# Performance work log

Hardware: AMD Instinct MI355X
Metric: run time of the kernel (lower is better)

Reference implementation:

```python
import math
import jax, jax.numpy as jnp
from jax import lax

D_MODEL = 1024
BATCH = 8
SEQ = 8192
DEPTH = 2

GRID_W = 64
CTX_LEN = 256
MIX_WIDTH = D_MODEL
F_WIDTH = D_MODEL // 4
F_GROUPS = 4
F_GROUP_DIM = F_WIDTH // F_GROUPS
ATT_WIDTH = D_MODEL // 2
ATT_HEADS = 4
V_DIM = ATT_WIDTH // ATT_HEADS
QK_DIM = V_DIM // 2
ATT_SCALE = QK_DIM ** -0.5
Q_BLOCK = 128
ROPE_HALF = QK_DIM // 2
ROPE_FREQS = ROPE_HALF // 2
ROPE_BASE = 10000.0
LRU_WIDTH = D_MODEL // 4
LRU_BLOCKS = 4
LRU_BLOCK_DIM = LRU_WIDTH // LRU_BLOCKS
LRU_C = 8.0
CONV_W = 4
CONV_LEFT = (CONV_W - 1) // 2
Q_OFF = F_WIDTH
K_OFF = Q_OFF + ATT_HEADS * 2 * QK_DIM
V_OFF = K_OFF + ATT_HEADS * 2 * QK_DIM
Y_OFF = V_OFF + ATT_WIDTH
R_OFF = Y_OFF + LRU_WIDTH
IN_WIDTH = R_OFF + LRU_WIDTH
N_GROUPS = 4
EXPERTS_PER_GROUP = 8
N_EXPERTS = N_GROUPS * EXPERTS_PER_GROUP
TOP_K = 2
D_EXPERT = D_MODEL // 2
MOE_BLOCK = 256
N_MOD = 6
EPS = 1e-6


def _rms(x, g):
    xf = x.astype(jnp.float32)
    y = xf * lax.rsqrt(jnp.mean(xf * xf, axis=-1, keepdims=True) + EPS)
    return (y * g.astype(jnp.float32)).astype(x.dtype)


def _modulation(cond, w, b):
    m = jax.nn.silu(cond) @ w + b
    return [m[:, None, i * D_MODEL:(i + 1) * D_MODEL] for i in range(N_MOD)]


def _adaln(x, g, shift, scale):
    return _rms(x, g) * (1 + scale) + shift


def _fourier_mix(u):
    B, T, _ = u.shape
    z = u.astype(jnp.float32).reshape(B, T, F_GROUPS, F_GROUP_DIM)
    y = jnp.fft.fft2(z, axes=(1, 3), norm='ortho').real
    return y.reshape(B, T, F_WIDTH).astype(u.dtype)


def _rope_axis(x, ang):
    cos = jnp.cos(ang)[None, :, None, None, :]
    sin = jnp.sin(ang)[None, :, None, None, :]
    x1, x2 = x[..., :ROPE_FREQS], x[..., ROPE_FREQS:]
    return jnp.concatenate([x1 * cos - x2 * sin, x2 * cos + x1 * sin], axis=-1)


def _rope2d(x, ang_row, ang_col):
    y = jnp.concatenate([_rope_axis(x[..., :ROPE_HALF], ang_row),
                         _rope_axis(x[..., ROPE_HALF:], ang_col)], axis=-1)
    return y.astype(x.dtype)


def _diff_attend(q, k, v, lam):
    s = jnp.einsum('bqhmd,bkhmd->bhmqk', q, k).astype(jnp.float32) * ATT_SCALE
    p = jax.nn.softmax(s, axis=-1)
    a = p[:, :, 0] - lam * p[:, :, 1]
    return jnp.einsum('bhqk,bkhd->bqhd', a.astype(v.dtype), v)


def _diff_head_out(o, subln_g, lam_init):
    B, T = o.shape[0], o.shape[1]
    return (_rms(o, subln_g) * (1 - lam_init)).reshape(B, T, ATT_WIDTH)


def _dwconv_centred(x, w, b):
    T = x.shape[1]
    xp = jnp.pad(x, ((0, 0), (CONV_LEFT, CONV_W - 1 - CONV_LEFT), (0, 0)))
    out = b
    for k in range(CONV_W):
        out = out + xp[:, k:k + T] * w[k]
    return out


def _rglru_coeffs(xr, w_a, b_a, w_x, b_x, lam):
    B, T, _ = xr.shape
    xg = xr.reshape(B, T, LRU_BLOCKS, LRU_BLOCK_DIM)
    r = jax.nn.sigmoid(jnp.einsum('btgi,gio->btgo', xg, w_a).reshape(B, T, LRU_WIDTH) + b_a)
    i = jax.nn.sigmoid(jnp.einsum('btgi,gio->btgo', xg, w_x).reshape(B, T, LRU_WIDTH) + b_x)
    log_a = -LRU_C * r.astype(jnp.float32) * jax.nn.softplus(-lam.astype(jnp.float32))
    a = jnp.exp(log_a)
    bt = jnp.sqrt(-jnp.expm1(2.0 * log_a)) * (i * xr).astype(jnp.float32)
    return a, bt


def _scan_combine(left, right):
    a_l, b_l = left
    a_r, b_r = right
    return a_l * a_r, a_r * b_l + b_r


def _linear_scan(a, b, h0, reverse):
    if h0 is not None:
        idx = -1 if reverse else 0
        b = b.at[:, idx].add(a[:, idx] * h0)
    _, h = lax.associative_scan(_scan_combine, (a, b), reverse=reverse, axis=1)
    return h


def _mixer(hx, hc, p, lam_init, need_ctx):
    B, S, _ = hx.shape
    ux = hx @ p['w_in']
    uc = hc @ p['w_in']

    def split_qkv(u):
        T = u.shape[1]
        q = _rms(u[..., Q_OFF:K_OFF].reshape(B, T, ATT_HEADS, 2, QK_DIM), p['q_norm_g'])
        k = _rms(u[..., K_OFF:V_OFF].reshape(B, T, ATT_HEADS, 2, QK_DIM), p['k_norm_g'])
        v = u[..., V_OFF:Y_OFF].reshape(B, T, ATT_HEADS, V_DIM)
        return q, k, v

    qx, kx, vx = split_qkv(ux)
    qc, kc, vc = split_qkv(uc)
    rows_n = S // GRID_W
    row = jnp.repeat(jnp.arange(rows_n, dtype=jnp.float32), GRID_W)
    col = jnp.tile(jnp.arange(GRID_W, dtype=jnp.float32), rows_n)
    freqs = ROPE_BASE ** (-jnp.arange(ROPE_FREQS, dtype=jnp.float32) / ROPE_FREQS)
    ang_r = row[:, None] * freqs
    ang_c = col[:, None] * freqs
    qx = _rope2d(qx, ang_r, ang_c)
    kx = _rope2d(kx, ang_r, ang_c)
    lam = (jnp.exp(jnp.sum(p['lq1'] * p['lk1']).astype(jnp.float32))
           - jnp.exp(jnp.sum(p['lq2'] * p['lk2']).astype(jnp.float32)) + lam_init)
    k_all = jnp.concatenate([kc, kx], axis=1)
    v_all = jnp.concatenate([vc, vx], axis=1)
    nb = S // Q_BLOCK
    qb = qx.reshape(B, nb, Q_BLOCK, ATT_HEADS, 2, QK_DIM).transpose(1, 0, 2, 3, 4, 5)
    ob = lax.map(lambda qq: _diff_attend(qq, k_all, v_all, lam), qb)
    att_x = _diff_head_out(ob.transpose(1, 0, 2, 3, 4).reshape(B, S, ATT_HEADS, V_DIM),
                           p['subln_g'], lam_init)

    def coeffs(xr, d):
        return _rglru_coeffs(xr, p['gate_a_w'][d], p['gate_a_b'][d], p['gate_x_w'][d],
                             p['gate_x_b'][d], p['lru_lambda'][d])

    xr_c = _dwconv_centred(uc[..., R_OFF:], p['conv_w'], p['conv_b'])
    xr_x = _dwconv_centred(ux[..., R_OFF:], p['conv_w'], p['conv_b'])
    a, bt = coeffs(xr_c, 0)
    hc_f = _linear_scan(a, bt, None, False)
    a, bt = coeffs(xr_c, 1)
    hc_b = _linear_scan(a, bt, None, True)
    a, bt = coeffs(xr_x, 0)
    hx_f = _linear_scan(a, bt, hc_f[:, -1], False)
    a, bt = coeffs(xr_x, 1)
    hx_b = _linear_scan(a, bt, hc_b[:, 0], True)
    rec_x = (jax.nn.gelu(ux[..., Y_OFF:R_OFF]).astype(jnp.float32) * (hx_f + hx_b)).astype(hx.dtype)

    y_x = jnp.concatenate([_fourier_mix(ux[..., :F_WIDTH]), att_x, rec_x], axis=-1) @ p['w_out']
    if not need_ctx:
        return y_x, None
    att_c = _diff_head_out(_diff_attend(qc, kc, vc, lam), p['subln_g'], lam_init)
    rec_c = (jax.nn.gelu(uc[..., Y_OFF:R_OFF]).astype(jnp.float32) * (hc_f + hc_b)).astype(hc.dtype)
    y_c = jnp.concatenate([_fourier_mix(uc[..., :F_WIDTH]), att_c, rec_c], axis=-1) @ p['w_out']
    return y_x, y_c


def _hier_moe(xt, w_group, b_group, w_router, b_router, w1, w3, w2):
    N, D = xt.shape
    gp = jax.nn.softmax((xt @ w_group).astype(jnp.float32) + b_group, axis=-1)
    g_idx = jnp.argmax(gp, axis=-1).astype(jnp.int32)
    p_g = jnp.take_along_axis(gp, g_idx[:, None], axis=1)
    el = (xt @ w_router).astype(jnp.float32) + b_router
    cols = g_idx[:, None] * EXPERTS_PER_GROUP + jnp.arange(EXPERTS_PER_GROUP, dtype=jnp.int32)[None]
    el_g = jnp.take_along_axis(el, cols, axis=1)
    top_v, top_i = lax.top_k(el_g, TOP_K)
    wts = jax.nn.softmax(top_v, axis=-1) * p_g
    eid = g_idx[:, None] * EXPERTS_PER_GROUP + top_i.astype(jnp.int32)

    A = N * TOP_K
    eid_f = eid.reshape(A)
    tok_f = jnp.repeat(jnp.arange(N, dtype=jnp.int32), TOP_K)
    w_f = wts.reshape(A)
    order = jnp.argsort(eid_f)
    se, st, sw = eid_f[order], tok_f[order], w_f[order]
    counts = jnp.zeros((N_EXPERTS,), jnp.int32).at[eid_f].add(1)
    starts = jnp.cumsum(counts) - counts
    padded = (counts + MOE_BLOCK - 1) // MOE_BLOCK * MOE_BLOCK
    pends = jnp.cumsum(padded)
    pstarts = pends - padded
    dest = pstarts[se] + jnp.arange(A, dtype=jnp.int32) - starts[se]
    n_blocks = -(-A // MOE_BLOCK) + N_EXPERTS
    P = n_blocks * MOE_BLOCK
    slot_tok = jnp.full((P,), N, jnp.int32).at[dest].set(st)
    slot_w = jnp.zeros((P,), jnp.float32).at[dest].set(sw)
    block_exp = jnp.minimum(jnp.searchsorted(pends, jnp.arange(n_blocks, dtype=jnp.int32) * MOE_BLOCK,
                                             side='right'), N_EXPERTS - 1).astype(jnp.int32)
    xpad = jnp.concatenate([xt, jnp.zeros((1, D), xt.dtype)], axis=0)

    def body(acc, blk):
        e, toks, ws = blk
        xb = xpad[toks]
        hb = jax.nn.silu(xb @ w1[e]) * (xb @ w3[e])
        yb = (hb @ w2[e]) * ws[:, None].astype(xb.dtype)
        return acc.at[toks].add(yb), None

    acc, _ = lax.scan(body, jnp.zeros((N + 1, D), xt.dtype),
                      (block_exp, slot_tok.reshape(n_blocks, MOE_BLOCK), slot_w.reshape(n_blocks, MOE_BLOCK)))
    return acc[:N]


def setup_inputs(seed: int = 0) -> dict:
    key = jax.random.key(seed)
    ks = jax.random.split(key, 32)
    L, D = DEPTH, D_MODEL

    def nrm(k, shape, s):
        return jax.random.normal(k, shape, jnp.float32) * s

    u = jax.random.uniform(ks[22], (L, 2, LRU_WIDTH), jnp.float32, minval=0.9, maxval=0.999)
    s_lru = u ** (1.0 / LRU_C)
    return {
        'x': nrm(ks[0], (BATCH, SEQ, D), 1.0),
        'c': nrm(ks[1], (BATCH, D), 1.0),
        'ctx': nrm(ks[2], (BATCH, CTX_LEN, D), 1.0),
        'c_ctx': nrm(ks[3], (D,), 1.0),
        'w_mod': nrm(ks[4], (L, D, N_MOD * D), 0.5 * D ** -0.5),
        'b_mod': nrm(ks[5], (L, N_MOD * D), 0.01),
        'norm1_g': 1.0 + nrm(ks[6], (L, D), 0.02),
        'norm2_g': 1.0 + nrm(ks[7], (L, D), 0.02),
        'w_in': nrm(ks[8], (L, D, IN_WIDTH), D ** -0.5),
        'q_norm_g': 1.0 + nrm(ks[9], (L, QK_DIM), 0.02),
        'k_norm_g': 1.0 + nrm(ks[10], (L, QK_DIM), 0.02),
        'lambda_q1': nrm(ks[11], (L, QK_DIM), 0.1),
        'lambda_k1': nrm(ks[12], (L, QK_DIM), 0.1),
        'lambda_q2': nrm(ks[13], (L, QK_DIM), 0.1),
        'lambda_k2': nrm(ks[14], (L, QK_DIM), 0.1),
        'subln_g': 1.0 + nrm(ks[15], (L, V_DIM), 0.02),
        'conv_w': nrm(ks[16], (L, CONV_W, LRU_WIDTH), CONV_W ** -0.5),
        'conv_b': nrm(ks[17], (L, LRU_WIDTH), 0.01),
        'gate_a_w': nrm(ks[18], (L, 2, LRU_BLOCKS, LRU_BLOCK_DIM, LRU_BLOCK_DIM), LRU_BLOCK_DIM ** -0.5),
        'gate_a_b': nrm(ks[19], (L, 2, LRU_WIDTH), 0.01),
        'gate_x_w': nrm(ks[20], (L, 2, LRU_BLOCKS, LRU_BLOCK_DIM, LRU_BLOCK_DIM), LRU_BLOCK_DIM ** -0.5),
        'gate_x_b': nrm(ks[21], (L, 2, LRU_WIDTH), 0.01),
        'lru_lambda': jnp.log(s_lru) - jnp.log1p(-s_lru),
        'w_out': nrm(ks[23], (L, MIX_WIDTH, D), MIX_WIDTH ** -0.5),
        'w_group': nrm(ks[24], (L, D, N_GROUPS), D ** -0.5),
        'b_group': nrm(ks[25], (L, N_GROUPS), 0.01),
# ... rest of the reference not shown
```

## Files before the change

kernel.hip:

```cpp
#include <hip/hip_runtime.h>
#include <hip/hip_cooperative_groups.h>
#include <cstdio>
namespace cg = cooperative_groups;

typedef _Float16 half_t;
typedef _Float16 h8 __attribute__((ext_vector_type(8)));
typedef _Float16 h4 __attribute__((ext_vector_type(4)));
typedef __fp16 fp16x2 __attribute__((ext_vector_type(2)));
typedef unsigned u4 __attribute__((ext_vector_type(4)));
typedef float f4 __attribute__((ext_vector_type(4)));
typedef float f16v __attribute__((ext_vector_type(16)));
#define DI __device__ __forceinline__
__device__ __forceinline__ int tid_opaque() { int t = threadIdx.x; asm volatile("" : "+v"(t)); return t; }
#define TIDX tid_opaque()

constexpr int D = 1024, NB_ = 8, SEQ = 8192, CL = 256;
constexpr int TC = NB_ * CL;
constexpr int TX = NB_ * SEQ;
constexpr int TA = TC + TX;
constexpr int KV = CL + SEQ;
constexpr int NIN = 2560;
constexpr int LCAP = 2 * TA;
constexpr float EPS = 1e-6f;

struct Params {
  const float *x, *c, *ctx, *c_ctx, *w_mod, *b_mod, *norm1_g, *norm2_g, *w_in, *q_norm_g, *k_norm_g, *lq1, *lk1, *lq2, *lk2,
      *subln_g, *conv_w, *conv_b, *gate_a_w, *gate_a_b, *gate_x_w, *gate_x_b, *lru_lambda, *w_out, *w_group, *b_group,
      *w_router, *b_router, *w1, *w3, *w2;
  float* out; char* ws;
  half_t *WtIn, *WtOut, *Wt1, *Wt3, *Wt2;
  float* mod; float2* rope; float2* tw; half_t *DA, *DB, *DC; float* consts; int* cnt; int* qctr; float* tokW; int* list;
  float* xcbuf; half_t* WrH;
  half_t *hx, *mix, *q, *kall, *vT, *QF, *gy, *rr; float2* lsum; float* lcar; half_t* GA; half_t *H, *yA;
};


constexpr size_t al256(size_t x) { return (x + 255) & ~(size_t)255; }
constexpr size_t O_WtIn = 0;
constexpr size_t O_WtOut = O_WtIn + al256((size_t)2 * NIN * 1024 * 2);
constexpr size_t O_Wt1 = O_WtOut + al256((size_t)2 * 1024 * 1024 * 2);
constexpr size_t O_Wt3 = O_Wt1 + al256((size_t)64 * 524288 * 2);
constexpr size_t O_Wt2 = O_Wt3 + al256((size_t)64 * 524288 * 2);
constexpr size_t O_mod = O_Wt2 + al256((size_t)64 * 524288 * 2);
constexpr size_t O_rope = O_mod + al256((size_t)2 * 9 * 6144 * 4);
constexpr size_t O_tw = O_rope + al256(128 * 16 * 8);
constexpr size_t O_DA = O_tw + al256(8192 * 8);
constexpr size_t O_DB = O_DA + al256(16384 * 2);
constexpr size_t O_DC = O_DB + al256(32768 * 2);
constexpr size_t O_consts = O_DC + al256(131072 * 2);
constexpr size_t O_cnt = O_consts + 256;
constexpr size_t O_qctr = O_cnt + 256;
constexpr size_t O_bar = O_qctr + 256;
constexpr size_t O_tokW = O_bar + 256;
constexpr size_t O_list = O_tokW + al256((size_t)2 * TA * 4);
constexpr size_t O_xcbuf = O_list + al256((size_t)32 * LCAP * 4);
constexpr size_t O_WrT = O_xcbuf + al256((size_t)TC * D * 4);
constexpr size_t O_hx = O_WrT + al256((size_t)2 * 2 * 48 * 1024 * 2);
constexpr size_t O_mix = O_hx + al256((size_t)TA * D * 2);
constexpr size_t O_regB = O_mix + al256((size_t)TA * D * 2);
constexpr size_t O_q = O_regB;
constexpr size_t O_kall = O_q + al256((size_t)TA * 512 * 2);
constexpr size_t O_vT = O_kall + al256((size_t)NB_ * KV * 512 * 2);
constexpr size_t O_QF = O_vT + al256((size_t)NB_ * 4 * 128 * KV * 2);
constexpr size_t O_gy = O_QF + al256((size_t)TA * 512 * 2);
constexpr size_t O_rr = O_gy + al256((size_t)TA * 256 * 2);
constexpr size_t O_lsum = O_rr + al256((size_t)TA * 256 * 2);
constexpr size_t O_lcar = O_lsum + al256((size_t)16 * 132 * 256 * 8);
constexpr size_t O_GA = O_lcar + al256((size_t)16 * 132 * 256 * 4);
constexpr size_t O_mixer_end = O_GA + al256((size_t)NB_ * 64 * 256 * 256 * 2);
constexpr size_t O_H = O_regB;
constexpr size_t O_yA = O_H + al256((size_t)(2 * TA + 32 * 256) * 512 * 2);
constexpr size_t O_moe_end = O_yA + al256((size_t)2 * TA * D * 2);
constexpr size_t WS_NEED = O_mixer_end > O_moe_end ? O_mixer_end : O_moe_end;
DI void bind_ws(Params& P) {
  char* w = P.ws;
  P.WtIn = (half_t*)(w + O_WtIn); P.WtOut = (half_t*)(w + O_WtOut); P.Wt1 = (half_t*)(w + O_Wt1); P.Wt3 = (half_t*)(w + O_Wt3); P.Wt2 = (half_t*)(w + O_Wt2);
  P.mod = (float*)(w + O_mod); P.rope = (float2*)(w + O_rope); P.tw = (float2*)(w + O_tw); P.DA = (half_t*)(w + O_DA); P.DB = (half_t*)(w + O_DB); P.DC = (half_t*)(w + O_DC);
  P.consts = (float*)(w + O_consts); P.cnt = (int*)(w + O_cnt); P.qctr = (int*)(w + O_qctr); P.tokW = (float*)(w + O_tokW); P.list = (int*)(w + O_list);
  P.xcbuf = (float*)(w + O_xcbuf); P.WrH = (half_t*)(w + O_WrT); P.hx = (half_t*)(w + O_hx); P.mix = (half_t*)(w + O_mix);
  P.q = (half_t*)(w + O_q); P.kall = (half_t*)(w + O_kall); P.vT = (half_t*)(w + O_vT); P.QF = (half_t*)(w + O_QF); P.gy = (half_t*)(w + O_gy); P.rr = (half_t*)(w + O_rr);
  P.lsum = (float2*)(w + O_lsum); P.lcar = (float*)(w + O_lcar); P.GA = (half_t*)(w + O_GA); P.H = (half_t*)(w + O_H); P.yA = (half_t*)(w + O_yA);
}
DI float shx(float v, int o) { int ln = TIDX & 63; return __builtin_bit_cast(float, __builtin_amdgcn_ds_bpermute((ln ^ o) << 2, __builtin_bit_cast(int, v))); }
DI float shi(float v, int idx) { return __builtin_bit_cast(float, __builtin_amdgcn_ds_bpermute(idx << 2, __builtin_bit_cast(int, v))); }
DI float wave_sum(float v) {
#pragma unroll
  for (int o = 32; o; o >>= 1) v += shx(v, o);
  return v;
}
DI void glds16(const void* g, void* l) {
  __builtin_amdgcn_global_load_lds((const unsigned*)g, (unsigned*)l, 16, 0, 0);
}
DI void wait_vm0() { asm volatile("s_waitcnt vmcnt(0)" ::: "memory"); }
DI f4 mfma16(h8 a, h8 b, f4 c) { return __builtin_amdgcn_mfma_f32_16x16x32_f16(a, b, c, 0, 0, 0); }
DI f16v mfma32(h8 a, h8 b, f16v c) { return __builtin_amdgcn_mfma_f32_32x32x16_f16(a, b, c, 0, 0, 0); }
DI unsigned pk2(float a, float b) { fp16x2 r = __builtin_amdgcn_cvt_pkrtz(a, b); return __builtin_bit_cast(unsigned, r); }
DI float sigmoidf_(float x) { return 1.f / (1.f + __expf(-x)); }
DI float gelu_tanh(float x) {
  float u = 0.7978845608028654f * (x + 0.044715f * x * x * x);
  float e = __expf(2.f * u);
  float t = 1.f - 2.f / (e + 1.f);
  return 0.5f * x * (1.f + t);
}
DI int row_mod(int r) { return r < TC ? 8 : ((r - TC) >> 13); }

DI void transpose_tile(const float* src, int lds_, half_t* dst, int ldd, float* tile) {
  const int tid = TIDX, n = tid & 63, kq = tid >> 6;
#pragma unroll 4
  for (int i = 0; i < 16; i++) { int k = i * 4 + kq; tile[k * 65 + n] = src[(size_t)k * lds_ + n]; }
  __syncthreads();
#pragma unroll 4
  for (int i = 0; i < 16; i++) { int nn = i * 4 + kq; dst[(size_t)nn * ldd + n] = (half_t)tile[n * 65 + nn]; }
  __syncthreads();
}

DI void phase0(const Params& P, char* smem) {
  float* tile = (float*)smem;
  const int tid = TIDX;
  constexpr int NT = 26112, NF = 128, NM = 192, NX = 6;
  for (int t = blockIdx.x; t < NT + NF + NM + NX; t += gridDim.x) {
    if (t < NT) {
      const float* src; half_t* dst; int lds_, ldd;
      if (t < 1024) {
        int l = t / 512, r = t % 512, kt = r / 32, nt = r % 32;
        src = P.w_in + (size_t)l * 1024 * 2304 + (size_t)kt * 64 * 2304 + 256 + nt * 64; lds_ = 2304;
        dst = P.WtIn + (size_t)l * NIN * 1024 + (size_t)(512 + nt * 64) * 1024 + kt * 64; ldd = 1024;
      } else if (t < 1536) {
        int u = t - 1024, l = u / 256, r = u % 256, kt = r / 16, nt = r % 16;
        src = P.w_out + (size_t)l * 1048576 + (size_t)kt * 64 * 1024 + nt * 64; lds_ = 1024;
        dst = P.WtOut + (size_t)l * 1048576 + (size_t)nt * 64 * 1024 + kt * 64; ldd = 1024;
      } else if (t < 1536 + 16384) {
        int u = t - 1536; const float* w = P.w1; half_t* o = P.Wt1;
        if (u >= 8192) { u -= 8192; w = P.w3; o = P.Wt3; }
        int le = u / 128, r = u % 128, kt = r / 8, nt = r % 8;
        src = w + (size_t)le * 524288 + (size_t)kt * 64 * 512 + nt * 64; lds_ = 512;
        dst = o + (size_t)le * 524288 + (size_t)nt * 64 * 1024 + kt * 64; ldd = 1024;
      } else {
        int u = t - 1536 - 16384, le = u / 128, r = u % 128, kt = r / 16, nt = r % 16;
        src = P.w2 + (size_t)le * 524288 + (size_t)kt * 64 * 1024 + nt * 64; lds_ = 1024;
        dst = P.Wt2 + (size_t)le * 524288 + (size_t)nt * 64 * 512 + kt * 64; ldd = 512;
      }
      transpose_tile(src, lds_, dst, ldd, tile);
    } else if (t < NT + NF) {
      int f = t - NT, l = f / 64, r = f % 64, kt = r / 4, g = r % 4;
      float* cst = tile + 64 * 65; float* snt = cst + 64;
      const float* src = P.w_in + (size_t)l * 1024 * 2304 + (size_t)kt * 64 * 2304 + g * 64;
      { int n = tid & 63, kq = tid >> 6;
        for (int i = 0; i < 16; i++) { int k = i * 4 + kq; tile[k * 65 + n] = src[(size_t)k * 2304 + n]; } }
      if (tid < 64) { float s, c; sincospif((float)tid / 32.f, &s, &c); cst[tid] = c; snt[tid] = s; }
      __syncthreads();
      int k = tid & 63, jq = tid >> 6;
      half_t* o = P.WtIn + (size_t)l * NIN * 1024 + kt * 64 + k;
      for (int jj = 0; jj < 16; jj++) {
        int j = jq * 16 + jj; float ac = 0.f, as = 0.f;
        for (int c = 0; c < 64; c++) { float v = tile[k * 65 + c]; int idx = (c * j) & 63; ac += v * cst[idx]; as += v * snt[idx]; }
        o[(size_t)(g * 64 + j) * 1024] = (half_t)(ac * 0.125f);
        o[(size_t)(256 + g * 64 + j) * 1024] = (half_t)(-as * 0.125f);
      }
      __syncthreads();
    } else if (t < NT + NF + NM) {
      int mi = t - NT - NF, l = mi / 96, col0 = (mi % 96) * 64;
      float* scond = tile; float* red = tile + 9216;
      for (int idx = tid; idx < 9216; idx += 256) {
        int n = idx >> 10, k = idx & 1023; float v = n < 8 ? P.c[n * 1024 + k] : P.c_ctx[k];
        scond[idx] = v / (1.f + expf(-v));
      }
      __syncthreads();
      int col = tid & 63, kq = tid >> 6; float acc[9];
#pragma unroll
      for (int n = 0; n < 9; n++) acc[n] = 0.f;
      const float* w = P.w_mod + ((size_t)l * 1024 + kq * 256) * 6144 + col0 + col;
#pragma unroll 4
      for (int k = 0; k < 256; k++) {
        float wv = w[(size_t)k * 6144];
#pragma unroll
        for (int n = 0; n < 9; n++) acc[n] += scond[n * 1024 + kq * 256 + k] * wv;
      }
#pragma unroll
      for (int n = 0; n < 9; n++) red[(kq * 9 + n) * 64 + col] = acc[n];
      __syncthreads();
      for (int idx = tid; idx < 576; idx += 256) {
        int n = idx / 64, cc = idx % 64;
        float s = red[(0 * 9 + n) * 64 + cc] + red[(1 * 9 + n) * 64 + cc] + red[(2 * 9 + n) * 64 + cc] + red[(3 * 9 + n) * 64 + cc];
        P.mod[(size_t)(l * 9 + n) * 6144 + col0 + cc] = s + P.b_mod[l * 6144 + col0 + cc];
      }
      __syncthreads();
    } else {
      int m = t - NT - NF - NM;
      if (m == 0) {
        for (int idx = tid; idx < 128 * 16; idx += 256) {
          int pos = idx >> 4, i = idx & 15; float f = powf(10000.f, -(float)i / 16.f); float ang = (float)pos * f;
          float s, c; sincosf(ang, &s, &c); P.rope[idx] = make_float2(c, s);
        }
      } else if (m == 1) {
        for (int j = tid; j < 8192; j += 256) { float s, c; sincospif((float)j / 4096.f, &s, &c); P.tw[j] = make_float2(c, s); }
      } else if (m == 2) {
        for (int idx = tid; idx < 16384; idx += 256) {
          int mm = idx >> 7, k = idx & 127, part = mm >> 6, f1 = mm & 63, pp = k >> 6, a = k & 63;
          float s, c; sincospif((float)((a * f1) & 63) / 32.f, &s, &c);
          float v = part == 0 ? (pp == 0 ? c : s) : (pp == 0 ? -s : c);
          P.DA[idx] = (half_t)(v * 0.125f);
        }
      } else if (m == 3) {
        for (int idx = tid; idx < 32768; idx += 256) {
          int mm = idx >> 8, k = idx & 255, part = k >> 7, bb = k & 127;
          float s, c; sincospif((float)((bb * mm) & 127) / 64.f, &s, &c);
          P.DB[idx] = (half_t)((part == 0 ? c : s) * 0.08838834764831845f);
        }
      } else if (m == 4) {
        for (int idx = tid; idx < 131072; idx += 256) {
          int mm = idx >> 9, k = idx & 511, part = k >> 8, tt = k & 255;
          float s, c; sincospif((float)((tt * mm) & 255) / 128.f, &s, &c);
          P.DC[idx] = (half_t)((part == 0 ? c : s) * 0.0625f);
        }
      } else {
        for (int idx = tid; idx < 2 * 48 * 1024; idx += 256) {
          int l = idx / 49152, r = idx % 49152, col = r >> 10, k = r & 1023;
          float w = col < 4 ? P.w_group[((size_t)l * 1024 + k) * 4 + col] : (col < 36 ? P.w_router[((size_t)l * 1024 + k) * 32 + col - 4] : 0.f);
          half_t hi = (half_t)w, lo = (half_t)(w - (float)hi);
          P.WrH[(size_t)(l * 2) * 49152 + r] = hi; P.WrH[(size_t)(l * 2 + 1) * 49152 + r] = lo;
        }
        if (tid < 2) {
          int l = tid; float s1 = 0.f, s2 = 0.f, mq = 0.f, mk = 0.f;
          for (int i = 0; i < 64; i++) {
            s1 += P.lq1[l * 64 + i] * P.lk1[l * 64 + i]; s2 += P.lq2[l * 64 + i] * P.lk2[l * 64 + i];
            mq = fmaxf(mq, fabsf(P.q_norm_g[l * 64 + i])); mk = fmaxf(mk, fabsf(P.k_norm_g[l * 64 + i]));
          }
          float lam_init = 0.8f - 0.6f * expf(-0.3f * (float)l);
          P.consts[l * 4 + 0] = expf(s1) - expf(s2) + lam_init;
          P.consts[l * 4 + 1] = 8.f * mq * mk * 1.4426950408889634f * 1.002f - 15.f;
          P.consts[l * 4 + 2] = lam_init;
        }
        if (tid < 64) P.cnt[tid] = 0;
        if (tid < 64) P.qctr[tid] = 0;
      }
    }
  }
}

DI void row1_phase(const Params& P, int combine_l, int norm_l, int r_begin) {
  const int lane = TIDX & 63, gw = blockIdx.x * 4 + (TIDX >> 6), nw = gridDim.x * 4;
  for (int r = r_begin + gw; r < TA; r += nw) {
    const int n = row_mod(r);
    float v[16];
    if (combine_l < 0) {
      const float* src = r < TC ? P.ctx + (size_t)r * D : P.x + (size_t)(r - TC) * D;
#pragma unroll
      for (int i = 0; i < 4; i++) { float4 t = *(const float4*)(src + i * 256 + lane * 4); v[i*4] = t.x; v[i*4+1] = t.y; v[i*4+2] = t.z; v[i*4+3] = t.w; }
    } else {
      float* xm = r < TC ? P.xcbuf + (size_t)r * D : P.out + (size_t)(r - TC) * D;
      const float* g2 = P.mod + (size_t)(combine_l * 9 + n) * 6144 + 5 * 1024;
      const half_t* y0 = P.yA + (size_t)(2 * r) * D; const half_t* y1 = y0 + D;
#pragma unroll
      for (int i = 0; i < 4; i++) {
        int c = i * 256 + lane * 4;
// ... 623 lines not shown
  for (int t = 0; t < ntile; t++) {
    wait_vm0();
    raw_barrier();
    if (t + 1 < ntile) issue(t + 1);
    const unsigned cur = sbase + (t % 3) * 32768;
    h8 kfa[8], kfb[8];
#pragma unroll
    for (int st = 0; st < 4; st++) {
      kfa[st] = lds128(cur + koff[0] + (((st * 2 + hh) ^ ksw) << 4));
      kfa[4 + st] = lds128(cur + koff[0] + (((8 + st * 2 + hh) ^ ksw) << 4));
    }
#pragma unroll
    for (int st = 0; st < 4; st++) {
      kfb[st] = lds128(cur + koff[1] + (((st * 2 + hh) ^ ksw) << 4));
      kfb[4 + st] = lds128(cur + koff[1] + (((8 + st * 2 + hh) ^ ksw) << 4));
    }
    WAIT_LGKM(8);
#pragma unroll
    for (int i = 0; i < 8; i++) tie(kfa[i]);
    half_step(kfa, cur, 0);
    WAIT_LGKM(0);
#pragma unroll
    for (int i = 0; i < 8; i++) tie(kfb[i]);
    half_step(kfb, cur, 1);
  }
  {
    h8 vf[8];
#pragma unroll
    for (int sp = 0; sp < 2; sp++)
#pragma unroll
      for (int dt = 0; dt < 4; dt++) vf[sp * 4 + dt] = lds128(pendV + voff[dt] + (((pendkt * 4 + sp * 2 + hh) ^ vsw) << 4));
    WAIT_LGKM(0);
#pragma unroll
    for (int i = 0; i < 8; i++) tie(vf[i]);
#pragma unroll
    for (int sp = 0; sp < 2; sp++)
#pragma unroll
      for (int dt = 0; dt < 4; dt++) { o0[dt] = mfma32(vf[sp * 4 + dt], pp0[sp], o0[dt]); o1[dt] = mfma32(vf[sp * 4 + dt], pp1[sp], o1[dt]); }
  }
  raw_barrier();
  ls0 += shx(ls0, 32); ls1 += shx(ls1, 32);
  const float i0 = 1.f / ls0, i1 = lam / ls1;
  float ss = 0.f;
#pragma unroll
  for (int dt = 0; dt < 4; dt++)
#pragma unroll
    for (int i = 0; i < 16; i++) { float v = o0[dt][i] * i0 - o1[dt][i] * i1; o0[dt][i] = v; ss += v * v; }
  ss += shx(ss, 32);
  const float mult = rsqrtf(ss * (1.f / 128.f) + EPS) * (1.f - lam_init);
  const float* sg = P.subln_g + l * 128;
  half_t* dst = P.mix + (size_t)myrow * D + 256 + head * 128;
#pragma unroll
  for (int dt = 0; dt < 4; dt++)
#pragma unroll
    for (int g = 0; g < 4; g++) {
      const int d0 = dt * 32 + 8 * g + 4 * hh;
      float4 gv = *(const float4*)(sg + d0);
      h4 o; o[0] = (half_t)(o0[dt][4*g] * mult * gv.x); o[1] = (half_t)(o0[dt][4*g+1] * mult * gv.y);
      o[2] = (half_t)(o0[dt][4*g+2] * mult * gv.z); o[3] = (half_t)(o0[dt][4*g+3] * mult * gv.w);
      *(h4*)(dst + d0) = o;
    }
}

DI int swz128(int row, int colh) { return row * 128 + ((((colh >> 3)) ^ ((row >> 1) & 7)) << 4) + (colh & 7) * 2; }
DI void lru_load_w(const Params& P, int l, int g, char* Wt) {
  const int tid = TIDX;
  for (int dg = 0; dg < 4; dg++) {
    const int dir = dg >> 1;
    const float* w = ((dg & 1) ? P.gate_x_w : P.gate_a_w) + ((size_t)((l * 2 + dir) * 4 + g)) * 4096;
    for (int idx = tid; idx < 4096; idx += 256) { int i = idx >> 6, o = idx & 63; *(half_t*)(Wt + dg * 8192 + swz128(o, i)) = (half_t)w[idx]; }
  }
}
DI void lru_tile(const Params& P, int l, int b, int tile, int g, char* smem, bool final) {
  const int tid = TIDX, lane = tid & 63, wave = tid >> 6, fr = lane & 15, fq = lane >> 4;
  char* Wt = smem;
  char* xr16 = smem + 32768;
  float2* ab = (float2*)(smem + 40960);
  half_t* raw = (half_t*)(smem + 40960);
  float2* subst = (float2*)(smem + 73728);
  const int ch = tid & 63, tq = tid >> 6, gc = g * 64 + ch;
  const int T = tile < 4 ? CL : SEQ;
  const int t0 = tile < 4 ? tile * 64 : (tile - 4) * 64;
  const int rowbase = tile < 4 ? b * CL : TC + b * SEQ;
  __syncthreads();
  for (int idx = tid; idx < 67 * 8; idx += 256) {
    int row = idx >> 3, c = idx & 7, tt = t0 - 1 + row;
    h8 v = {0, 0, 0, 0, 0, 0, 0, 0};
    if (tt >= 0 && tt < T) v = *(const h8*)(P.rr + (size_t)(rowbase + tt) * 256 + g * 64 + c * 8);
    *(h8*)(raw + row * 64 + c * 8) = v;
  }
  float gyv[16];
  if (final) {
#pragma unroll
    for (int e = 0; e < 16; e++) gyv[e] = (float)P.gy[(size_t)(rowbase + t0 + tq * 16 + e) * 256 + gc];
  }
  const float cw0 = P.conv_w[(l * 4 + 0) * 256 + gc], cw1 = P.conv_w[(l * 4 + 1) * 256 + gc], cw2 = P.conv_w[(l * 4 + 2) * 256 + gc],
              cw3 = P.conv_w[(l * 4 + 3) * 256 + gc], cb = P.conv_b[l * 256 + gc];
  __syncthreads();
  {
    float v[19];
#pragma unroll
    for (int e = 0; e < 19; e++) v[e] = (float)raw[(tq * 16 + e) * 64 + ch];
    __syncthreads();
#pragma unroll
    for (int e = 0; e < 16; e++) {
      float xv = cb + cw0 * v[e] + cw1 * v[e + 1] + cw2 * v[e + 2] + cw3 * v[e + 3];
      *(half_t*)(xr16 + swz128(tq * 16 + e, ch)) = (half_t)xv;
    }
  }
  __syncthreads();
  float hsum[16];
#pragma unroll
  for (int e = 0; e < 16; e++) hsum[e] = 0.f;
#pragma unroll 1
  for (int dir = 0; dir < 2; dir++) {
    {
      f4 acc[2][4];
#pragma unroll
      for (int gt = 0; gt < 2; gt++)
#pragma unroll
        for (int n = 0; n < 4; n++) acc[gt][n] = (f4){0.f, 0.f, 0.f, 0.f};
#pragma unroll
      for (int kk = 0; kk < 2; kk++) {
        int row = wave * 16 + fr;
        h8 af = *(const h8*)(xr16 + row * 128 + (((kk * 4 + fq) ^ ((row >> 1) & 7)) << 4));
#pragma unroll
        for (int gt = 0; gt < 2; gt++)
#pragma unroll
          for (int n = 0; n < 4; n++) {
            int orow = n * 16 + fr;
            h8 bf = *(const h8*)(Wt + (dir * 2 + gt) * 8192 + orow * 128 + (((kk * 4 + fq) ^ ((orow >> 1) & 7)) << 4));
            acc[gt][n] = mfma16(af, bf, acc[gt][n]);
          }
      }
#pragma unroll
      for (int n = 0; n < 4; n++) {
        const int cc = (l * 2 + dir) * 256 + g * 64 + n * 16 + fr;
        const float ba = P.gate_a_b[cc], bx = P.gate_x_b[cc];
        const float sp8 = -8.f * log1pf(__expf(-P.lru_lambda[cc]));
#pragma unroll
        for (int j = 0; j < 4; j++) {
          int tl = wave * 16 + fq * 4 + j, c2 = n * 16 + fr;
          float xv = (float)*(const half_t*)(xr16 + swz128(tl, c2));
          float rg = sigmoidf_(acc[0][n][j] + ba), ig = sigmoidf_(acc[1][n][j] + bx);
          float log_a = rg * sp8;
          float a = __expf(log_a);
          float x2 = 2.f * log_a;
          float om = -x2 * (1.f + x2 * (0.5f + x2 * (0.16666667f + x2 * (0.041666668f + x2 * (0.008333334f + x2 * 0.0013888889f)))));
          om = x2 < -0.4f ? 1.f - a * a : om;
          ab[tl * 64 + c2] = make_float2(a, sqrtf(om) * (ig * xv));
        }
      }
    }
    __syncthreads();
    float2 av[16];
    {
      float A = 1.f, h = 0.f;
#pragma unroll
      for (int e = 0; e < 16; e++) {
        int ee = dir == 0 ? e : 15 - e;
        av[e] = ab[(tq * 16 + ee) * 64 + ch];
        h = av[e].x * h + av[e].y; A *= av[e].x;
      }
      subst[tq * 64 + ch] = make_float2(A, h);
    }
    __syncthreads();
    const size_t sidx = ((size_t)((b * 2 + dir) * 132 + tile)) * 256 + gc;
    if (!final) {
      if (tq == 0) {
        float A = 1.f, h = 0.f;
#pragma unroll
        for (int s = 0; s < 4; s++) { float2 ss = subst[(dir == 0 ? s : 3 - s) * 64 + ch]; h = ss.x * h + ss.y; A *= ss.x; }
        P.lsum[sidx] = make_float2(A, h);
      }
    } else {
      float h = P.lcar[sidx];
      if (dir == 0) { for (int s = 0; s < tq; s++) { float2 ss = subst[s * 64 + ch]; h = ss.x * h + ss.y; } }
      else { for (int s = 3; s > tq; s--) { float2 ss = subst[s * 64 + ch]; h = ss.x * h + ss.y; } }
#pragma unroll
      for (int e = 0; e < 16; e++) {
        int ee = dir == 0 ? e : 15 - e;
        h = av[e].x * h + av[e].y;
#pragma unroll
        for (int q = 0; q < 16; q++) hsum[q] += (q == ee) ? h : 0.f;
      }
    }
    __syncthreads();
  }
  if (final) {
#pragma unroll
    for (int e = 0; e < 16; e++)
      P.mix[(size_t)(rowbase + t0 + tq * 16 + e) * D + 768 + gc] = (half_t)(gyv[e] * hsum[e]);
  }
}
DI void lru_carry_item(const Params& P, int it) {
  const int ch = TIDX, dir = it & 1;
  const size_t base = (size_t)it * 132 * 256 + ch;
  float c = 0.f;
#pragma unroll 4
  for (int k = 0; k < 132; k++) {
    int tile = dir == 0 ? k : (k < 4 ? 3 - k : 135 - k);
    float2 s = P.lsum[base + (size_t)tile * 256];
    P.lcar[base + (size_t)tile * 256] = c;
    c = s.x * c + s.y;
  }
}

DI void fft_load(const half_t* src, size_t rs, int nrows, char* Bt, int rowbytes, int k0) {
  for (int idx = TIDX; idx < nrows * 16; idx += 256) {
    int kr = idx >> 4, cc = idx & 15, k = k0 + kr;
    h8 v = *(const h8*)(src + (size_t)kr * rs + cc * 8);
#pragma unroll
    for (int u = 0; u < 8; u++) { int n = cc * 8 + u; *(half_t*)(Bt + n * rowbytes + ((((k >> 3)) ^ (n & 15)) << 4) + (k & 7) * 2) = v[u]; }
  }
}
template <class RF>
DI void fft_mma(const half_t* Dm, int ldD, int nkk, const char* Bt, int rowbytes, f4 (&acc)[4][4], RF arow) {
  const int lane = TIDX & 63, wave = TIDX >> 6, fr = lane & 15, fq = lane >> 4, wc = wave & 1;
#pragma unroll 1
  for (int kk = 0; kk < nkk; kk++) {
    h8 af[4], bf[4];
#pragma unroll
    for (int ms = 0; ms < 4; ms++) af[ms] = *(const h8*)(Dm + (size_t)arow(ms) * ldD + kk * 32 + fq * 8);
#pragma unroll
    for (int ns = 0; ns < 4; ns++) { int n = wc * 64 + ns * 16 + fr; bf[ns] = *(const h8*)(Bt + n * rowbytes + (((kk * 4 + fq) ^ (n & 15)) << 4)); }
#pragma unroll
    for (int ms = 0; ms < 4; ms++)
#pragma unroll
      for (int ns = 0; ns < 4; ns++) acc[ms][ns] = mfma16(af[ms], bf[ns], acc[ms][ns]);
  }
}
DI void zero44(f4 (&acc)[4][4]) {
#pragma unroll
  for (int m = 0; m < 4; m++)
#pragma unroll
    for (int n = 0; n < 4; n++) acc[m][n] = (f4){0.f, 0.f, 0.f, 0.f};
}
DI void fftA_item(const Params& P, int it, char* smem) {
  const int b = it >> 8, bb = (it >> 1) & 127, chh = it & 1;
  const int lane = TIDX & 63, wave = TIDX >> 6, fr = lane & 15, fq = lane >> 4, wr = wave >> 1, wc = wave & 1;
  __syncthreads();
  fft_load(P.QF + (size_t)(TC + b * SEQ + bb) * 512 + chh * 128, (size_t)128 * 512, 64, smem, 256, 0);
  fft_load(P.QF + (size_t)(TC + b * SEQ + bb) * 512 + 256 + chh * 128, (size_t)128 * 512, 64, smem, 256, 64);
  __syncthreads();
  f4 acc[4][4]; zero44(acc);
  fft_mma(P.DA, 128, 4, smem, 256, acc, [&](int ms) { return (ms >> 1) * 64 + wr * 32 + (ms & 1) * 16 + fr; });
#pragma unroll
  for (int ms = 0; ms < 2; ms++)
#pragma unroll
    for (int j = 0; j < 4; j++) {
      const int f1 = wr * 32 + ms * 16 + fq * 4 + j;
      const float2 w = P.tw[(bb * f1) & 8191];
      half_t* d0 = P.GA + ((size_t)(b * 64 + f1) * 256 + bb) * 256 + chh * 128 + wc * 64 + fr;
#pragma unroll
      for (int ns = 0; ns < 4; ns++) {
        float gr = acc[ms][ns][j], gi = acc[ms + 2][ns][j];
        d0[ns * 16] = (half_t)(gr * w.x + gi * w.y);
        d0[(size_t)128 * 256 + ns * 16] = (half_t)(gi * w.x - gr * w.y);
      }
    }
}
DI void fftB_item(const Params& P, int it, char* smem) {
  const int b = it >> 7, f1 = (it >> 1) & 63, chh = it & 1;
  const int lane = TIDX & 63, wave = TIDX >> 6, fr = lane & 15, fq = lane >> 4, wr = wave >> 1, wc = wave & 1;
  __syncthreads();
  fft_load(P.GA + (size_t)(b * 64 + f1) * 256 * 256 + chh * 128, 256, 256, smem, 512, 0);
  __syncthreads();
  f4 acc[4][4]; zero44(acc);
  fft_mma(P.DB, 256, 8, smem, 512, acc, [&](int ms) { return wr * 64 + ms * 16 + fr; });
#pragma unroll
  for (int ms = 0; ms < 4; ms++)
#pragma unroll
    for (int j = 0; j < 4; j++) {
      const int f2 = wr * 64 + ms * 16 + fq * 4 + j;
      half_t* d0 = P.mix + (size_t)(TC + b * SEQ + f1 + 64 * f2) * D + chh * 128 + wc * 64 + fr;
// ... 36 lines not shown
    const int g = blockIdx.x & 3;
    lru_load_w(P, l, g, smem);
    for (int u = blockIdx.x >> 2; u < NB_ * 132; u += gridDim.x >> 2) lru_tile(P, l, u / 132, u % 132, g, smem, false);
  }
  int stage = 0;
  for (;;) {
    __syncthreads();
    if (TIDX == 0) *s_item = stage == 0 ? atomicAdd(&P.qctr[8 + qi * 8 + (blockIdx.x & 7)], 1) : atomicAdd(&P.qctr[qi], 1);
    __syncthreads();
    int it = *s_item;
    int kind = -1, b = 0, head = 0, row0 = 0, nk = 0;
    if (stage == 0) {
      if (it >= 256) { stage = 1; continue; }
      const int pair = (blockIdx.x & 7) + 8 * (it >> 6);
      b = pair >> 2; head = pair & 3; row0 = TC + b * SEQ + (it & 63) * 128; nk = KV; kind = 0;
    } else {
      if (it >= total) break;
      if (it < nC) { b = it >> 3; head = (it >> 1) & 3; row0 = b * CL + (it & 1) * 128; nk = CL; kind = 0; }
      else if (it < nC + nFA) { kind = 1; it -= nC; }
      else { kind = 2; it -= nC + nFA; }
    }
    if (kind == 0) attn_item(P, l, b, head, row0, nk, smem);
    else if (kind == 1) fftA_item(P, it, smem);
    else fftC_item(P, it, smem);
  }
}

DI void grid_barrier(unsigned* ctr, unsigned target) {
  asm volatile("s_waitcnt vmcnt(0)" ::: "memory");
  __syncthreads();
  if (threadIdx.x == 0) {
    __builtin_amdgcn_fence(__ATOMIC_RELEASE, "agent");
    asm volatile("s_waitcnt vmcnt(0)" ::: "memory");
    __hip_atomic_fetch_add(ctr, 1u, __ATOMIC_RELAXED, __HIP_MEMORY_SCOPE_AGENT);
    while (__hip_atomic_load(ctr, __ATOMIC_RELAXED, __HIP_MEMORY_SCOPE_AGENT) < target) __builtin_amdgcn_s_sleep(1);
    __builtin_amdgcn_fence(__ATOMIC_ACQUIRE, "agent");
    asm volatile("s_waitcnt vmcnt(0)" ::: "memory");
  }
  __syncthreads();
}
__global__ void __launch_bounds__(256, 1) fwd_megakernel(Params Pin) {
  Params P = Pin; bind_ws(P);
  __shared__ __attribute__((aligned(16))) char smem[147456 + 8192];
  __shared__ int tb[33];
  __shared__ int s_item;
  cg::grid_group grid = cg::this_grid();
  unsigned* bar = (unsigned*)(P.ws + O_bar); unsigned bk = 0;
#ifndef PH
#define PH 0xFFFF
#endif
#if PH & 1
  phase0(P, smem);
#endif
  grid.sync();
  for (int l = 0; l < 2; l++) {
#if PH & 2
    row1_phase(P, l == 0 ? -1 : 0, l, 0);
#endif
    grid_barrier(bar, (++bk) * gridDim.x);
#if PH & 4
    gemm_in_phase(P, l, smem);
#ifdef DUP_GEMM
    grid_barrier(bar, (++bk) * gridDim.x);
    gemm_in_phase(P, l, smem);
#endif
#endif
    grid_barrier(bar, (++bk) * gridDim.x);
#if PH & 8
    mix_phase(P, l, smem, &s_item, l);
#ifdef DUP_MIX
    grid_barrier(bar, (++bk) * gridDim.x);
    mix_phase(P, l, smem, &s_item, 2 + l);
#endif
#endif
    grid_barrier(bar, (++bk) * gridDim.x);
#if PH & 16
    if (blockIdx.x >= gridDim.x - 16) lru_carry_item(P, gridDim.x - 1 - blockIdx.x);
    for (int it = blockIdx.x; it < 1024; it += gridDim.x) fftB_item(P, it, smem);
#endif
    grid_barrier(bar, (++bk) * gridDim.x);
#if PH & 512
    {
      const int g = blockIdx.x & 3;
      __syncthreads();
      lru_load_w(P, l, g, smem);
      for (int u = blockIdx.x >> 2; u < NB_ * 132; u += gridDim.x >> 2) lru_tile(P, l, u / 132, u % 132, g, smem, true);
    }
#endif
    grid_barrier(bar, (++bk) * gridDim.x);
#if PH & 32
    gemm_out_phase(P, l, smem);
#endif
    grid_barrier(bar, (++bk) * gridDim.x);
#if PH & 64
    row2_phase(P, l, l == 0 ? 0 : TC, smem);
#endif
    grid_barrier(bar, (++bk) * gridDim.x);
#if PH & 128
    moe_e1_phase(P, l, smem, tb);
#ifdef DUP_GEMM
    grid_barrier(bar, (++bk) * gridDim.x);
    moe_e1_phase(P, l, smem, tb);
#endif
#endif
    grid_barrier(bar, (++bk) * gridDim.x);
#if PH & 256
    moe_e2_phase(P, l, smem, tb);
#ifdef DUP_GEMM
    grid_barrier(bar, (++bk) * gridDim.x);
    moe_e2_phase(P, l, smem, tb);
#endif
#endif
    grid_barrier(bar, (++bk) * gridDim.x);
  }
#if PH & 2
  row1_phase(P, 1, -1, TC);
#endif
}

extern "C" void kernel_launch(void* const* d_in, const int* in_sizes, int n_in, void* d_out, int out_size, void* d_ws, size_t ws_size,
                              hipStream_t stream) {
  static int grid_blocks = 0;
  if (!grid_blocks) {
    int dev = 0, cus = 0, per_cu = 0;
    hipGetDevice(&dev);
    hipDeviceGetAttribute(&cus, hipDeviceAttributeMultiprocessorCount, dev);
    hipOccupancyMaxActiveBlocksPerMultiprocessor(&per_cu, fwd_megakernel, 256, 0);
    if (per_cu > 2) per_cu = 2;
    grid_blocks = cus * per_cu;
  }
  Params p{};
  const float** pin = (const float**)&p;
  for (int i = 0; i < 31; i++) pin[i] = (const float*)d_in[i];
  p.out = (float*)d_out;
  p.ws = (char*)d_ws;
  if (WS_NEED > ws_size) { fprintf(stderr, "workspace too small: need %zu have %zu\n", (size_t)WS_NEED, ws_size); return; }
  hipMemsetAsync((char*)d_ws + O_bar, 0, 256, stream);
  void* args[] = {&p};
  hipError_t e = hipLaunchCooperativeKernel((void*)fwd_megakernel, dim3(grid_blocks), dim3(256), args, 0, stream);
  if (e != hipSuccess) fprintf(stderr, "cooperative launch failed: %s (grid %d)\n", hipGetErrorString(e), grid_blocks);
}
```

Baseline: 11.80 ms.

## Cache LRU gate coefficients in fp16 and skip recompute in final scan pass

The first LRU pass now stores per-timestep (log a, b) pairs packed as fp16 into a scratch buffer (reusing P.hx). The final pass reads them back instead of recomputing the conv and gate GEMMs, and no longer loads the gate weights. The weight-transpose prologue also moves to float4 loads and h8 stores over 64x256 tiles, and the modulation loop is unrolled further. This trades recompute for extra global traffic. The fp16 storage of log_a and b may lose precision, and it relies on the hx buffer being free at that point.

After: 11.28 ms. 1.05x faster.

```diff
diff --git a/kernel.hip b/kernel.hip
--- a/kernel.hip
+++ b/kernel.hip
@@ -104,43 +104,55 @@
 }
 DI int row_mod(int r) { return r < TC ? 8 : ((r - TC) >> 13); }
 
-DI void transpose_tile(const float* src, int lds_, half_t* dst, int ldd, float* tile) {
-  const int tid = TIDX, n = tid & 63, kq = tid >> 6;
-#pragma unroll 4
-  for (int i = 0; i < 16; i++) { int k = i * 4 + kq; tile[k * 65 + n] = src[(size_t)k * lds_ + n]; }
+DI void transpose_tile4(const float* src, int lds_, half_t* dst, int ldd, float* tile) {
+  const int tid = TIDX;
+  {
+    const int k0 = tid >> 6, c4 = tid & 63;
+    const float* sp = src + (size_t)k0 * lds_ + c4 * 4;
+    float* tp = tile + (c4 >> 4) * 4352 + k0 * 68 + (c4 & 15) * 4;
+#pragma unroll
+    for (int i = 0; i < 16; i++) *(float4*)(tp + i * 4 * 68) = *(const float4*)(sp + (size_t)i * 4 * lds_);
+  }
   __syncthreads();
-#pragma unroll 4
-  for (int i = 0; i < 16; i++) { int nn = i * 4 + kq; dst[(size_t)nn * ldd + n] = (half_t)tile[n * 65 + nn]; }
+#pragma unroll
+  for (int i = 0; i < 8; i++) {
+    int idx = i * 256 + tid, j = idx >> 9, r = idx & 511, kc = r >> 6, n = r & 63;
+    const float* t = tile + j * 4352 + kc * 8 * 68 + n;
+    h8 o;
+#pragma unroll
+    for (int u = 0; u < 8; u++) o[u] = (half_t)t[u * 68];
+    *(h8*)(dst + (size_t)(j * 64 + n) * ldd + kc * 8) = o;
+  }
   __syncthreads();
 }
 
 DI void phase0(const Params& P, char* smem) {
   float* tile = (float*)smem;
   const int tid = TIDX;
-  constexpr int NT = 26112, NF = 128, NM = 192, NX = 6;
+  constexpr int NT = 6528, NF = 128, NM = 192, NX = 6;
   for (int t = blockIdx.x; t < NT + NF + NM + NX; t += gridDim.x) {
     if (t < NT) {
       const float* src; half_t* dst; int lds_, ldd;
-      if (t < 1024) {
-        int l = t / 512, r = t % 512, kt = r / 32, nt = r % 32;
+      if (t < 256) {
+        int l = t / 128, r = t % 128, kt = r / 8, nt = (r % 8) * 4;
         src = P.w_in + (size_t)l * 1024 * 2304 + (size_t)kt * 64 * 2304 + 256 + nt * 64; lds_ = 2304;
         dst = P.WtIn + (size_t)l * NIN * 1024 + (size_t)(512 + nt * 64) * 1024 + kt * 64; ldd = 1024;
-      } else if (t < 1536) {
-        int u = t - 1024, l = u / 256, r = u % 256, kt = r / 16, nt = r % 16;
+      } else if (t < 384) {
+        int u = t - 256, l = u / 64, r = u % 64, kt = r / 4, nt = (r % 4) * 4;
         src = P.w_out + (size_t)l * 1048576 + (size_t)kt * 64 * 1024 + nt * 64; lds_ = 1024;
         dst = P.WtOut + (size_t)l * 1048576 + (size_t)nt * 64 * 1024 + kt * 64; ldd = 1024;
-      } else if (t < 1536 + 16384) {
-        int u = t - 1536; const float* w = P.w1; half_t* o = P.Wt1;
-        if (u >= 8192) { u -= 8192; w = P.w3; o = P.Wt3; }
-        int le = u / 128, r = u % 128, kt = r / 8, nt = r % 8;
+      } else if (t < 384 + 4096) {
+        int u = t - 384; const float* w = P.w1; half_t* o = P.Wt1;
+        if (u >= 2048) { u -= 2048; w = P.w3; o = P.Wt3; }
+        int le = u / 32, r = u % 32, kt = r / 2, nt = (r % 2) * 4;
         src = w + (size_t)le * 524288 + (size_t)kt * 64 * 512 + nt * 64; lds_ = 512;
         dst = o + (size_t)le * 524288 + (size_t)nt * 64 * 1024 + kt * 64; ldd = 1024;
       } else {
-        int u = t - 1536 - 16384, le = u / 128, r = u % 128, kt = r / 16, nt = r % 16;
+        int u = t - 384 - 4096, le = u / 32, r = u % 32, kt = r / 4, nt = (r % 4) * 4;
         src = P.w2 + (size_t)le * 524288 + (size_t)kt * 64 * 1024 + nt * 64; lds_ = 1024;
         dst = P.Wt2 + (size_t)le * 524288 + (size_t)nt * 64 * 512 + kt * 64; ldd = 512;
       }
-      transpose_tile(src, lds_, dst, ldd, tile);
+      transpose_tile4(src, lds_, dst, ldd, tile);
     } else if (t < NT + NF) {
       int f = t - NT, l = f / 64, r = f % 64, kt = r / 4, g = r % 4;
       float* cst = tile + 64 * 65; float* snt = cst + 64;
@@ -170,7 +182,7 @@
 #pragma unroll
       for (int n = 0; n < 9; n++) acc[n] = 0.f;
       const float* w = P.w_mod + ((size_t)l * 1024 + kq * 256) * 6144 + col0 + col;
-#pragma unroll 4
+#pragma unroll 16
       for (int k = 0; k < 256; k++) {
         float wv = w[(size_t)k * 6144];
 #pragma unroll
@@ -960,18 +972,54 @@
   const int T = tile < 4 ? CL : SEQ;
   const int t0 = tile < 4 ? tile * 64 : (tile - 4) * 64;
   const int rowbase = tile < 4 ? b * CL : TC + b * SEQ;
+  unsigned* lab = (unsigned*)P.hx;
   __syncthreads();
+  if (final) {
+    float gyv[16], hsum[16];
+#pragma unroll
+    for (int e = 0; e < 16; e++) { gyv[e] = (float)P.gy[(size_t)(rowbase + t0 + tq * 16 + e) * 256 + gc]; hsum[e] = 0.f; }
+#pragma unroll 1
+    for (int dir = 0; dir < 2; dir++) {
+      unsigned pk[16];
+#pragma unroll
+      for (int e = 0; e < 16; e++) pk[e] = lab[((size_t)dir * TA + rowbase + t0 + tq * 16 + e) * 256 + gc];
+      float2 av[16];
+      float A = 1.f, h = 0.f;
+#pragma unroll
+      for (int e = 0; e < 16; e++) {
+        const int ee = dir == 0 ? e : 15 - e;
+        unsigned u = pk[0];
+#pragma unroll
+        for (int q = 1; q < 16; q++) u = (q == ee) ? pk[q] : u;
+        fp16x2 hv = __builtin_bit_cast(fp16x2, u);
+        av[e] = make_float2(__expf((float)hv[0]), (float)hv[1]);
+        h = av[e].x * h + av[e].y; A *= av[e].x;
+      }
+      subst[tq * 64 + ch] = make_float2(A, h);
+      __syncthreads();
+      h = P.lcar[((size_t)((b * 2 + dir) * 132 + tile)) * 256 + gc];
+      if (dir == 0) { for (int s2 = 0; s2 < tq; s2++) { float2 ss = subst[s2 * 64 + ch]; h = ss.x * h + ss.y; } }
+      else { for (int s2 = 3; s2 > tq; s2--) { float2 ss = subst[s2 * 64 + ch]; h = ss.x * h + ss.y; } }
+#pragma unroll
+      for (int e = 0; e < 16; e++) {
+        const int ee = dir == 0 ? e : 15 - e;
+        h = av[e].x * h + av[e].y;
+#pragma unroll
+        for (int q = 0; q < 16; q++) hsum[q] += (q == ee) ? h : 0.f;
+      }
+      __syncthreads();
+    }
+#pragma unroll
+    for (int e = 0; e < 16; e++)
+      P.mix[(size_t)(rowbase + t0 + tq * 16 + e) * D + 768 + gc] = (half_t)(gyv[e] * hsum[e]);
+    return;
+  }
   for (int idx = tid; idx < 67 * 8; idx += 256) {
     int row = idx >> 3, c = idx & 7, tt = t0 - 1 + row;
     h8 v = {0, 0, 0, 0, 0, 0, 0, 0};
     if (tt >= 0 && tt < T) v = *(const h8*)(P.rr + (size_t)(rowbase + tt) * 256 + g * 64 + c * 8);
     *(h8*)(raw + row * 64 + c * 8) = v;
   }
-  float gyv[16];
-  if (final) {
-#pragma unroll
-    for (int e = 0; e < 16; e++) gyv[e] = (float)P.gy[(size_t)(rowbase + t0 + tq * 16 + e) * 256 + gc];
-  }
   const float cw0 = P.conv_w[(l * 4 + 0) * 256 + gc], cw1 = P.conv_w[(l * 4 + 1) * 256 + gc], cw2 = P.conv_w[(l * 4 + 2) * 256 + gc],
               cw3 = P.conv_w[(l * 4 + 3) * 256 + gc], cb = P.conv_b[l * 256 + gc];
   __syncthreads();
@@ -987,9 +1035,6 @@
     }
   }
   __syncthreads();
-  float hsum[16];
-#pragma unroll
-  for (int e = 0; e < 16; e++) hsum[e] = 0.f;
 #pragma unroll 1
   for (int dir = 0; dir < 2; dir++) {
     {
@@ -1022,53 +1067,35 @@
           float xv = (float)*(const half_t*)(xr16 + swz128(tl, c2));
           float rg = sigmoidf_(acc[0][n][j] + ba), ig = sigmoidf_(acc[1][n][j] + bx);
           float log_a = rg * sp8;
-          float a = __expf(log_a);
           float x2 = 2.f * log_a;
           float om = -x2 * (1.f + x2 * (0.5f + x2 * (0.16666667f + x2 * (0.041666668f + x2 * (0.008333334f + x2 * 0.0013888889f)))));
-          om = x2 < -0.4f ? 1.f - a * a : om;
-          ab[tl * 64 + c2] = make_float2(a, sqrtf(om) * (ig * xv));
+          if (x2 < -0.4f) { float a = __expf(log_a); om = 1.f - a * a; }
+          ab[tl * 64 + c2] = make_float2(log_a, sqrtf(om) * (ig * xv));
         }
       }
     }
     __syncthreads();
-    float2 av[16];
     {
       float A = 1.f, h = 0.f;
 #pragma unroll
       for (int e = 0; e < 16; e++) {
-        int ee = dir == 0 ? e : 15 - e;
-        av[e] = ab[(tq * 16 + ee) * 64 + ch];
-        h = av[e].x * h + av[e].y; A *= av[e].x;
+        const int ee = dir == 0 ? e : 15 - e;
+        const float2 lb = ab[(tq * 16 + ee) * 64 + ch];
+        fp16x2 hv; hv[0] = (__fp16)lb.x; hv[1] = (__fp16)lb.y;
+        lab[((size_t)dir * TA + rowbase + t0 + tq * 16 + ee) * 256 + gc] = __builtin_bit_cast(unsigned, hv);
+        const float a = __expf((float)hv[0]), bt = (float)hv[1];
+        h = a * h + bt; A *= a;
       }
       subst[tq * 64 + ch] = make_float2(A, h);
     }
     __syncthreads();
-    const size_t sidx = ((size_t)((b * 2 + dir) * 132 + tile)) * 256 + gc;
-    if (!final) {
-      if (tq == 0) {
-        float A = 1.f, h = 0.f;
-#pragma unroll
-        for (int s = 0; s < 4; s++) { float2 ss = subst[(dir == 0 ? s : 3 - s) * 64 + ch]; h = ss.x * h + ss.y; A *= ss.x; }
-        P.lsum[sidx] = make_float2(A, h);
-      }
-    } else {
-      float h = P.lcar[sidx];
-      if (dir == 0) { for (int s = 0; s < tq; s++) { float2 ss = subst[s * 64 + ch]; h = ss.x * h + ss.y; } }
-      else { for (int s = 3; s > tq; s--) { float2 ss = subst[s * 64 + ch]; h = ss.x * h + ss.y; } }
-#pragma unroll
-      for (int e = 0; e < 16; e++) {
-        int ee = dir == 0 ? e : 15 - e;
-        h = av[e].x * h + av[e].y;
-#pragma unroll
-        for (int q = 0; q < 16; q++) hsum[q] += (q == ee) ? h : 0.f;
-      }
+    if (tq == 0) {
+      float A = 1.f, h = 0.f;
+#pragma unroll
+      for (int s2 = 0; s2 < 4; s2++) { float2 ss = subst[(dir == 0 ? s2 : 3 - s2) * 64 + ch]; h = ss.x * h + ss.y; A *= ss.x; }
+      P.lsum[((size_t)((b * 2 + dir) * 132 + tile)) * 256 + gc] = make_float2(A, h);
     }
     __syncthreads();
-  }
-  if (final) {
-#pragma unroll
-    for (int e = 0; e < 16; e++)
-      P.mix[(size_t)(rowbase + t0 + tq * 16 + e) * D + 768 + gc] = (half_t)(gyv[e] * hsum[e]);
   }
 }
 DI void lru_carry_item(const Params& P, int it) {
@@ -1271,8 +1298,6 @@
 #if PH & 512
     {
       const int g = blockIdx.x & 3;
-      __syncthreads();
-      lru_load_w(P, l, g, smem);
       for (int u = blockIdx.x >> 2; u < NB_ * 132; u += gridDim.x >> 2) lru_tile(P, l, u / 132, u % 132, g, smem, true);
     }
 #endif
```
